# Optimization experiments

Measured on AMD Instinct MI355X. Metric: run time of the kernel, lower is better.

## Reference

```python
"""Hybrid gated-parallel decoder layer (Griffin-style merge of structurally different mixers).

Inputs:
  x   (BATCH, SEQ, D_MODEL) float32  residual stream
  mem (BATCH, MEM_LEN, D_MODEL) float32  fixed memory tokens
  plus per-layer parameters stacked on a leading DEPTH axis.
Output:
  (BATCH, SEQ, D_MODEL) float32 : final RMSNorm of the residual stream after DEPTH layers.

Each layer: h = RMSNorm(x); one combined input projection of h is partitioned into
  [pool input | pool SiLU gate | retention q | k | v | retention SiLU gate |
   memory query | memory SiLU gate | merge gate pool | merge gate ret | merge gate mem].
Branch A: causal multi-scale average pooling (windows 2/4/8/16 on four channel groups,
  cumulative-sum form, minus the token), per-group linear map, per-channel scale.
Branch B: multi-scale retention (per-head decay gamma_h = 1 - 2^(-5-h)), rotary on q/k,
  chunkwise-recurrent form, per-head RMS group norm.
Branch C: 4-head cross-attention into the memory tokens.
Each branch output is multiplied by SiLU(its gate path), projected to D_MODEL, the three
branches are merged with per-channel sigmoid gates, then one output projection and a residual add.
"""
import jax, jax.numpy as jnp
from jax import lax
import numpy as np

D_MODEL = 4096
BATCH = 1
SEQ = 8192
DEPTH = 1

MEM_LEN = 256

POOL_WINDOWS = (2, 4, 8, 16)
POOL_GROUPS = 4
POOL_WIDTH = D_MODEL
POOL_GROUP_DIM = POOL_WIDTH // POOL_GROUPS

RET_QK_DIM = 256
RET_HEADS = D_MODEL // RET_QK_DIM
RET_V_DIM = 2 * RET_QK_DIM
RET_QK_WIDTH = RET_HEADS * RET_QK_DIM
RET_V_WIDTH = RET_HEADS * RET_V_DIM
RET_CHUNK = 128

MEM_HEADS = 4
MEM_WIDTH = D_MODEL
MEM_HEAD_DIM = MEM_WIDTH // MEM_HEADS

ROPE_BASE = 10000.0
NORM_EPS = 1e-6

IN_SPLITS = (POOL_WIDTH, POOL_WIDTH,
             RET_QK_WIDTH, RET_QK_WIDTH, RET_V_WIDTH, RET_V_WIDTH,
             MEM_WIDTH, MEM_WIDTH,
             D_MODEL, D_MODEL, D_MODEL)
IN_WIDTH = sum(IN_SPLITS)
IN_OFFSETS = tuple(int(o) for o in np.cumsum(IN_SPLITS)[:-1])


def rmsnorm(x, g):
    xf = x.astype(jnp.float32)
    y = xf * lax.rsqrt(jnp.mean(xf * xf, axis=-1, keepdims=True) + NORM_EPS)
    return (y * g.astype(jnp.float32)).astype(x.dtype)


def causal_multiscale_pool(u, w_group, scale):
    """u: (B,S,POOL_WIDTH). Trailing-window means (clipped at sequence start) minus token,
    per-group linear map, per-channel scale."""
    B, S, W = u.shape
    uf = u.astype(jnp.float32)
    c = jnp.concatenate([jnp.zeros((B, 1, W), jnp.float32), jnp.cumsum(uf, axis=1)], axis=1)
    c = c.reshape(B, S + 1, POOL_GROUPS, POOL_GROUP_DIM)
    t = jnp.arange(S)
    pooled = []
    for gi, w in enumerate(POOL_WINDOWS):
        cg = c[:, :, gi]
        lo = cg[:, jnp.maximum(t + 1 - w, 0)]
        cnt = jnp.minimum(t + 1, w).astype(jnp.float32)
        pooled.append((cg[:, 1:] - lo) / cnt[None, :, None])
    pooled = jnp.stack(pooled, axis=2)
    mixed = pooled - uf.reshape(B, S, POOL_GROUPS, POOL_GROUP_DIM)
    y = jnp.einsum('bsgd,gde->bsge', mixed, w_group.astype(jnp.float32))
    y = y.reshape(B, S, W) * scale.astype(jnp.float32)
    return y.astype(u.dtype)


def rope(x, pos):
    """x: (B,S,H,d), rotary with half-split layout."""
    half = x.shape[-1] // 2
    inv = ROPE_BASE ** (-jnp.arange(half, dtype=jnp.float32) / half)
    ang = pos[:, None] * inv[None, :]
    cos = jnp.cos(ang)[None, :, None, :]
    sin = jnp.sin(ang)[None, :, None, :]
    xf = x.astype(jnp.float32)
    x1, x2 = xf[..., :half], xf[..., half:]
    return jnp.concatenate([x1 * cos - x2 * sin, x2 * cos + x1 * sin], axis=-1)


def chunkwise_retention(q, k, v):
    """q,k: (B,S,H,dk) float32; v: (B,S,H,dv). Returns (B,S,H,dv) float32.
    o_t = sum_{s<=t} gamma_h^(t-s) (q_t . k_s) v_s, computed chunk by chunk with a carried state."""
    B, S, H, dk = q.shape
    dv = v.shape[-1]
    C = RET_CHUNK
    N = S // C
    lg = jnp.log1p(-(2.0 ** (-5.0 - jnp.arange(H, dtype=jnp.float32))))
    idx = jnp.arange(C, dtype=jnp.float32)
    diff = idx[:, None] - idx[None, :]
    intra = jnp.where(diff >= 0, jnp.exp(jnp.maximum(diff, 0.0)[None] * lg[:, None, None]), 0.0)
    q_decay = jnp.exp((idx + 1.0)[None, :] * lg[:, None])
    k_decay = jnp.exp((C - 1.0 - idx)[None, :] * lg[:, None])
    chunk_decay = jnp.exp(C * lg)

    def to_chunks(a):
        d = a.shape[-1]
        return a.astype(jnp.float32).reshape(B, N, C, H, d).transpose(1, 0, 3, 2, 4)

    def step(state, xs):
        qc, kc, vc = xs
        scores = jnp.einsum('bhid,bhjd->bhij', qc, kc) * intra[None]
        inner = jnp.einsum('bhij,bhje->bhie', scores, vc)
        cross = jnp.einsum('bhid,bhde->bhie', qc * q_decay[None, :, :, None], state)
        new_state = state * chunk_decay[None, :, None, None] + jnp.einsum(
            'bhjd,bhje->bhde', kc * k_decay[None, :, :, None], vc)
        return new_state, inner + cross

    s0 = jnp.zeros((B, H, dk, dv), jnp.float32)
    _, o = lax.scan(step, s0, (to_chunks(q), to_chunks(k), to_chunks(v)))
    return o.transpose(1, 0, 3, 2, 4).reshape(B, S, H, dv)


def memory_cross_attention(qm, km, vm):
    """qm: (B,S,Hm,dm); km, vm: (B,M,Hm,dm)."""
    scores = jnp.einsum('bshd,bmhd->bhsm', qm.astype(jnp.float32), km.astype(jnp.float32))
    p = jax.nn.softmax(scores * (MEM_HEAD_DIM ** -0.5), axis=-1)
    return jnp.einsum('bhsm,bmhd->bshd', p.astype(vm.dtype), vm)


def setup_inputs(seed: int = 0) -> dict:
    key = jax.random.key(seed)
    ks = jax.random.split(key, 16)
    f32 = jnp.float32

    def nrm(k, shape, fan_in):
        return jax.random.normal(k, shape, f32) * (fan_in ** -0.5)

    return {
        "x": jax.random.normal(ks[0], (BATCH, SEQ, D_MODEL), f32),
        "mem": jax.random.normal(ks[1], (BATCH, MEM_LEN, D_MODEL), f32),
        "norm_in": 1.0 + 0.02 * jax.random.normal(ks[2], (DEPTH, D_MODEL), f32),
        "norm_mem": 1.0 + 0.02 * jax.random.normal(ks[3], (DEPTH, D_MODEL), f32),
        "w_in": nrm(ks[4], (DEPTH, D_MODEL, IN_WIDTH), D_MODEL),
        "w_pool_group": nrm(ks[5], (DEPTH, POOL_GROUPS, POOL_GROUP_DIM, POOL_GROUP_DIM), POOL_GROUP_DIM),
        "pool_scale": 1.0 + 0.02 * jax.random.normal(ks[6], (DEPTH, POOL_WIDTH), f32),
        "w_mem_k": nrm(ks[7], (DEPTH, D_MODEL, MEM_WIDTH), D_MODEL),
        "w_mem_v": nrm(ks[8], (DEPTH, D_MODEL, MEM_WIDTH), D_MODEL),
        "w_proj_pool": nrm(ks[9], (DEPTH, POOL_WIDTH, D_MODEL), POOL_WIDTH),
        "w_proj_ret": nrm(ks[10], (DEPTH, RET_V_WIDTH, D_MODEL), RET_V_WIDTH),
        "w_proj_mem": nrm(ks[11], (DEPTH, MEM_WIDTH, D_MODEL), MEM_WIDTH),
        "w_out": nrm(ks[12], (DEPTH, D_MODEL, D_MODEL), D_MODEL),
        "norm_f": 1.0 + 0.02 * jax.random.normal(ks[13], (D_MODEL,), f32),
    }


def reference(x, mem, norm_in, norm_mem, w_in, w_pool_group, pool_scale, w_mem_k, w_mem_v,
              w_proj_pool, w_proj_ret, w_proj_mem, w_out, norm_f):
    B, S, _ = x.shape
    M = mem.shape[1]
    pos = jnp.arange(S, dtype=jnp.float32)
    for l in range(DEPTH):
        h = rmsnorm(x, norm_in[l])
        z = h @ w_in[l]
        (u_pool, g_pool, q, k, v, g_ret, q_mem, g_mem,
         a_pool, a_ret, a_mem) = jnp.split(z, IN_OFFSETS, axis=-1)

        pool_out = causal_multiscale_pool(u_pool, w_pool_group[l], pool_scale[l]) * jax.nn.silu(g_pool)
        branch_pool = pool_out @ w_proj_pool[l]

        qh = rope(q.reshape(B, S, RET_HEADS, RET_QK_DIM), pos)
        kh = rope(k.reshape(B, S, RET_HEADS, RET_QK_DIM), pos) * (RET_QK_DIM ** -0.5)
        vh = v.reshape(B, S, RET_HEADS, RET_V_DIM)
        o = chunkwise_retention(qh, kh, vh)
        o = o * lax.rsqrt(jnp.mean(o * o, axis=-1, keepdims=True) + NORM_EPS)
        ret_out = o.reshape(B, S, RET_V_WIDTH).astype(x.dtype) * jax.nn.silu(g_ret)
        branch_ret = ret_out @ w_proj_ret[l]

        memn = rmsnorm(mem, norm_mem[l])
        km = (memn @ w_mem_k[l]).reshape(B, M, MEM_HEADS, MEM_HEAD_DIM)
        vm = (memn @ w_mem_v[l]).reshape(B, M, MEM_HEADS, MEM_HEAD_DIM)
        mo = memory_cross_attention(q_mem.reshape(B, S, MEM_HEADS, MEM_HEAD_DIM), km, vm)
        mem_out = mo.reshape(B, S, MEM_WIDTH) * jax.nn.silu(g_mem)
        branch_mem = mem_out @ w_proj_mem[l]

        merged = (jax.nn.sigmoid(a_pool) * branch_pool
                  + jax.nn.sigmoid(a_ret) * branch_ret
                  + jax.nn.sigmoid(a_mem) * branch_mem)
        x = x + merged @ w_out[l]
    return rmsnorm(x, norm_f)
```

## Files before the change

### kernel.hip

```cpp
#include <hip/hip_runtime.h>
#include <cstdio>
#include <cstdint>
#ifndef BIG_ALIGN
#define BIG_ALIGN true
#endif
#ifndef BIG_SP2
#define BIG_SP2 true
#endif

#define LAS __attribute__((address_space(3)))
#define GAS __attribute__((address_space(1)))
typedef unsigned short bf16_t;
typedef short bf16x8 __attribute__((ext_vector_type(8)));
typedef float f32x4 __attribute__((ext_vector_type(4)));
typedef float f32x2 __attribute__((ext_vector_type(2)));
typedef unsigned u32x4 __attribute__((ext_vector_type(4)));
typedef unsigned u32x2 __attribute__((ext_vector_type(2)));

constexpr int SEQ = 8192, DM = 4096, MEML = 256, LDZ = 45056;
constexpr int NH = 16, DK = 256, DV = 512, CH = 256, NCH = SEQ / CH;
constexpr int ZO_U = 0, ZO_SGP = 4096, ZO_Q = 8192, ZO_K = 12288, ZO_SGR = 16384, ZO_QM = 24576, ZO_SGM = 28672, ZO_AP = 32768, ZO_AR = 36864, ZO_AM = 40960;
constexpr float NORM_EPS = 1e-6f;
constexpr int NWAVES = 8;

// ... 22 lines not shown
constexpr size_t WS_WK = WS_WG + (size_t)4 * 1024 * 1024 * 2;
constexpr size_t WS_WV = WS_WK + (size_t)DM * DM * 2;
constexpr size_t WS_WPP = WS_WV + (size_t)DM * DM * 2;
constexpr size_t WS_WPR = WS_WPP + (size_t)DM * DM * 2;
constexpr size_t WS_WPM = WS_WPR + (size_t)DM * 8192 * 2;
constexpr size_t WS_WO = WS_WPM + (size_t)DM * DM * 2;
constexpr size_t WS_H = WS_WO + (size_t)DM * DM * 2;
constexpr size_t WS_MEMN = WS_H + (size_t)SEQ * DM * 2;
constexpr size_t WS_ROPE = WS_MEMN + (size_t)MEML * DM * 2;
constexpr size_t WS_Z = WS_ROPE + (size_t)2 * SEQ * 128 * 4;
constexpr size_t WS_VS = WS_Z + (size_t)SEQ * LDZ * 2;
constexpr size_t WS_PQ = WS_VS + (size_t)NH * NCH * 512 * 512 * 2;
constexpr size_t WS_KDT = WS_PQ + (size_t)NH * SEQ * 512 * 2;
constexpr size_t WS_KVT = WS_KDT + (size_t)NH * NCH * 256 * 256 * 2;
constexpr size_t WS_O = WS_KVT + (size_t)NH * NCH * 512 * 256 * 2;
constexpr size_t WS_RETOUT = WS_O + (size_t)SEQ * 8192 * 2;
constexpr size_t WS_MIXED = WS_RETOUT + (size_t)SEQ * 8192 * 2;
constexpr size_t WS_POOLOUT = WS_MIXED + (size_t)SEQ * DM * 2;
constexpr size_t WS_MEMOUT = WS_POOLOUT + (size_t)SEQ * DM * 2;
constexpr size_t WS_KM = WS_MEMOUT + (size_t)SEQ * DM * 2;
constexpr size_t WS_VMT = WS_KM + (size_t)MEML * DM * 2;
constexpr size_t WS_PM = WS_VMT + (size_t)MEML * DM * 2;
constexpr size_t WS_MG = WS_PM + (size_t)4 * SEQ * 256 * 2;
constexpr size_t WS_MERGED = WS_MG + (size_t)SEQ * DM * 4;
constexpr size_t WS_KMP = WS_MERGED + (size_t)SEQ * DM * 2;
constexpr size_t WS_VMTP = WS_KMP + (size_t)8 * MEML * DM * 4;
constexpr size_t WS_END = WS_VMTP + (size_t)8 * MEML * DM * 4;

constexpr int RING_BYTES = 131072;
constexpr int TR_TILE_BYTES = 64 * 65 * 4;
constexpr int LDSCTL_OFF = 8 * TR_TILE_BYTES, MISC_OFF = LDSCTL_OFF + 320;
static_assert(LDSCTL_OFF >= RING_BYTES, "LDS map");
constexpr int LDS_BYTES = 147456;

__device__ __forceinline__ unsigned cvt_pk_bf16(float lo, float hi) { unsigned r; asm volatile("v_cvt_pk_bf16_f32 %0, %1, %2" : "=v"(r) : "v"(lo), "v"(hi)); return r; }
__device__ __forceinline__ float bf_lo(unsigned w) { return __uint_as_float(w << 16); }
__device__ __forceinline__ float bf_hi(unsigned w) { return __uint_as_float(w & 0xffff0000u); }
__device__ __forceinline__ f32x4 bf4_lo(u32x4 g) { return (f32x4){bf_lo(g.x), bf_hi(g.x), bf_lo(g.y), bf_hi(g.y)}; }
__device__ __forceinline__ f32x4 bf4_hi(u32x4 g) { return (f32x4){bf_lo(g.z), bf_hi(g.z), bf_lo(g.w), bf_hi(g.w)}; }
__device__ __forceinline__ u32x4 pack8(f32x4 a, f32x4 b) { u32x4 w; w.x = cvt_pk_bf16(a[0], a[1]); w.y = cvt_pk_bf16(a[2], a[3]); w.z = cvt_pk_bf16(b[0], b[1]); w.w = cvt_pk_bf16(b[2], b[3]); return w; }
__device__ __forceinline__ float sigm(float x) { return __builtin_amdgcn_rcpf(1.0f + __builtin_amdgcn_exp2f(-1.44269504f * x)); }
__device__ __forceinline__ void atomic_addf(float* p, float v) { (void)__hip_atomic_fetch_add(p, v, __ATOMIC_RELAXED, __HIP_MEMORY_SCOPE_AGENT); }
__device__ __forceinline__ int lane_id() { int l = (int)__builtin_amdgcn_mbcnt_hi(~0u, __builtin_amdgcn_mbcnt_lo(~0u, 0u)); asm volatile("" : "+v"(l)); return l; }
__device__ __forceinline__ float shx(float v, int lane, int mask) { return __int_as_float(__builtin_amdgcn_ds_bpermute((lane ^ mask) << 2, __float_as_int(v))); }
__device__ __forceinline__ float wave_sum(float v, int lane) {
#pragma unroll
    for (int o = 1; o < 64; o <<= 1) v += shx(v, lane, o);
    return v;
}

namespace pg8 {
constexpr int BM = 256, BK = 64, HALF = 128, HTB = HALF * BK * 2, STAGE_BYTES = 8 * HTB, NXCD = 8, WGM = 8;
__host__ __device__ __forceinline__ int lds_byte(int r, int c) { const int st = (r >> 4) * 2 + (c >> 5), rr = r & 15, cc = c & 31, ob = rr * 64 + cc * 2; return st * 1024 + (ob ^ (((ob >> 9) & 1) << 5)); }
__host__ __device__ __forceinline__ void stage_rc(int b, int& R, int& C) { const int st = b / 1024, sb = b % 1024, swz = sb ^ (((sb >> 9) & 1) << 5); R = (st >> 1) * 16 + swz / 64; C = (st & 1) * 32 + (swz % 64) / 2; }
__host__ __device__ __forceinline__ int perm32(int rho) { const int n = rho >> 4, i = rho & 15; return 8 * (i >> 2) + 4 * n + (i & 3); }

struct Unit { int pm, pn, b; };

struct StaticOrder {
    int nM, nN, nwg, G, c, wgm;
    __device__ void init(int nM_, int nN_, int G_, int c_, int wgm_ = 8) { nM = nM_; nN = nN_; nwg = nM * nN; G = G_; c = c_; wgm = wgm_; }
    __device__ bool next(int i, Unit& u) const {
        const long L = (long)i * G + c; if (L >= nwg) return false;
        int wgid = (int)L; { const int q = nwg / NXCD, r = nwg % NXCD, xcd = wgid % NXCD, off = wgid / NXCD; wgid = (xcd < r ? xcd * (q + 1) : r * (q + 1) + (xcd - r) * q) + off; }
        const int nig = wgm * nN, gid = wgid / nig, fm = gid * wgm, gsz = (nM - fm) < wgm ? (nM - fm) : wgm;
        u.pm = fm + ((wgid % nig) % gsz); u.pn = (wgid % nig) / gsz; u.b = 0; return true;
    }
    __device__ __forceinline__ void a_ready(const Unit&) const {}
    __device__ __forceinline__ void done(const Unit&) const {}
};
struct BatchOrder {
    int nM, nN, total, G, c;
    __device__ void init(int nb, int nM_, int nN_, int G_, int c_) { nM = nM_; nN = nN_; total = nb * nM * nN; G = G_; c = c_; }
    __device__ bool next(int i, Unit& u) const {
        const int L = i * G + c; if (L >= total) return false;
        u.pn = L % nN; const int t = L / nN; u.pm = t % nM; u.b = t / nM; return true;
    }
    __device__ __forceinline__ void a_ready(const Unit&) const {}
    __device__ __forceinline__ void done(const Unit&) const {}
};
template <int LDA, int LDB, int NT, int A_PM, int A_PN, int A_B, int B_PM, int B_PN, int B_B>
struct Prob {
    const bf16_t* A; const bf16_t* B;
    static constexpr int lda = LDA, ldb = LDB, nt = NT;
    __device__ __forceinline__ const char* a_base(const Unit& u) const { return (const char*)(A + (u.pm * A_PM + u.pn * A_PN + u.b * A_B)); }
    __device__ __forceinline__ const char* b_base(const Unit& u) const { return (const char*)(B + (u.pm * B_PM + u.pn * B_PN + u.b * B_B)); }
};

template <bool ALIGN_EPI = true, bool SP2 = true, class ProbT, class Epi, class Sched>
__device__ __forceinline__ void gemm_phase(LAS unsigned char* lds, const int wid, const ProbT P, const Sched& S, const Epi& E) {
    const int lane = lane_id(), tid = wid * 64 + lane, wr = wid >> 2, wc = wid & 3, fr = lane & 15, fq = lane >> 4;
    constexpr int nt = ProbT::nt;
    unsigned voffA[2], voffB[2];
#pragma unroll
    for (int i = 0; i < 2; ++i) { int R, C; stage_rc(tid * 16 + i * 8192, R, C); const int Rb = Epi::PERM ? ((R & ~31) + perm32(R & 31)) : R;
        voffA[i] = (unsigned)(R * ProbT::lda + C) * 2u; voffB[i] = (unsigned)(Rb * ProbT::ldb + C) * 2u; }
    const size_t kstep = (size_t)(BK * 2);
    constexpr size_t hstepA = (size_t)HALF * ProbT::lda * 2, hstepB = (size_t)HALF * ProbT::ldb * 2;
    const unsigned ldsw = (unsigned)wid * 1024u;
    const int aoff = lds_byte(wr * 64 + fr, fq * 8), boff = lds_byte(wc * 32 + fr, fq * 8);
#define PG8_SA(b, h) (((b) * 2 + (h)) * HTB)
#define PG8_SB(b, h) ((4 + (b) * 2 + (h)) * HTB)
#define PG8_STAGE(bufoff, gbase, voff) do { _Pragma("unroll") for (int _i = 0; _i < 2; ++_i) \
        __builtin_amdgcn_global_load_lds((const unsigned*)((const char*)(gbase) + (voff)[_i]), (LAS unsigned*)(lds + (bufoff) + ldsw + _i * 8192), 16, 0, 0); } while (0)
// ... 60 lines not shown
            PG8_STAGE(PG8_SB(0, 1), b2 + hstepB, voffB);
            PG8_WAIT_V(6); PG8_BAR; PG8_MMA(1, 1, At, B1); PG8_BAR;
            PG8_LDB(B0, 1, 0); PG8_SCHED; PG8_LDA(At, 1, 0); PG8_STAGE(PG8_SA(0, 1), a2 + hstepA, voffA);
            PG8_WAIT_L(8); PG8_BAR; PG8_WAIT_L(0); PG8_MMA(0, 0, At, B0); PG8_BAR; PG8_SCHED;
            PG8_LDB(B1, 1, 1); PG8_STAGE(PG8_SB(1, 0), b3, voffB);
            PG8_BAR; PG8_WAIT_L(0); PG8_MMA(0, 1, At, B1); PG8_BAR;
            PG8_LDA(At, 1, 1); PG8_STAGE(PG8_SA(1, 0), a3, voffA);
            PG8_BAR; PG8_WAIT_L(0); PG8_MMA(1, 0, At, B0); PG8_BAR; PG8_SCHED;
            PG8_STAGE(PG8_SB(1, 1), b3 + hstepB, voffB);
            PG8_WAIT_V(6); PG8_BAR; PG8_MMA(1, 1, At, B1); PG8_BAR;
            }
        }
        if constexpr (ALIGN_EPI) { if (wr == 0) PG8_BAR; }
        E(acc, cur, wr, wc); S.done(cur);
        if (!has_next) break;
#pragma unroll
        for (int a = 0; a < 2; ++a)
#pragma unroll
            for (int b = 0; b < 2; ++b)
#pragma unroll
                for (int m = 0; m < 4; ++m)
#pragma unroll
                    for (int n = 0; n < 2; ++n) acc[a][b][m][n] = (f32x4){0.f, 0.f, 0.f, 0.f};
        cur = nxt; cA = nA; cB = nB; ++ui;
        if constexpr (ALIGN_EPI) { if (wr == 1) PG8_BAR; }
    }
    PG8_WAIT_V(0);
    if constexpr (!ALIGN_EPI) { if (wr == 0) PG8_BAR; }
    PG8_BAR;
#undef PG8_SA
#undef PG8_SB
#undef PG8_STAGE
#undef PG8_LDA
#undef PG8_LDB
#undef PG8_MMA
#undef PG8_WAIT_V
#undef PG8_WAIT_L
#undef PG8_BAR
// ... 130 lines not shown
                for (int bj = 0; bj < 2; ++bj) {
                    const int dd = (lr0 + rg) - (lc + bj * 128);
                    const float g0 = __builtin_amdgcn_exp2f((float)(dd - 7) * lg);
                    f32x4 v0 = acc[ai][bj][m][0], v1 = acc[ai][bj][m][1];
#pragma unroll
                    for (int e = 0; e < 4; ++e) { v0[e] = (dd - e) >= 0 ? v0[e] * (g0 * gp[e]) : 0.f; v1[e] = (dd - 4 - e) >= 0 ? v1[e] * (g0 * gp[4 + e]) : 0.f; }
                    *(u32x4*)(base + (size_t)rg * 512 + bj * 128) = pack8(v0, v1);
                }
                asm volatile("" ::: "memory");
            }
    }
};

struct EpiRetOut {
    static constexpr bool PERM = true;
    bf16_t* O; float* RS;
    __device__ __forceinline__ void operator()(AccRef acc, const Unit& u, int wr, int wc) const {
        const int lane_ = lane_id(), fr = lane_ & 15, fq = lane_ >> 4;
        const int row0 = u.pm * 256 + wr * 64 + fr;
        bf16_t* base = O + (size_t)row0 * 8192 + u.b * 512 + u.pn * 256 + wc * 32 + fq * 8;
#pragma unroll
        for (int ai = 0; ai < 2; ++ai)
#pragma unroll
            for (int m = 0; m < 4; ++m) { const int rg = ROWG(ai, m);
                float s = 0.f;
#pragma unroll
                for (int bj = 0; bj < 2; ++bj) { const f32x4 v0 = acc[ai][bj][m][0], v1 = acc[ai][bj][m][1];
                    s += (v0[0] * v0[0] + v0[1] * v0[1]) + (v0[2] * v0[2] + v0[3] * v0[3]) + (v1[0] * v1[0] + v1[1] * v1[1]) + (v1[2] * v1[2] + v1[3] * v1[3]);
                    *(u32x4*)(base + (size_t)rg * 8192 + bj * 128) = pack8(v0, v1); }
                s += shx(s, lane_, 16); s += shx(s, lane_, 32);
                if (fq == 0) atomic_addf(RS + (size_t)u.b * SEQ + row0 + rg, s);
                asm volatile("" ::: "memory");
            }
    }
};

struct EpiMemS {
    static constexpr bool PERM = true;
    bf16_t* Pm; float* RSm;
    __device__ __forceinline__ void operator()(AccRef acc, const Unit& u, int wr, int wc) const {
        const int lane_ = lane_id(), fr = lane_ & 15, fq = lane_ >> 4;
        const int row0 = u.pm * 256 + wr * 64 + fr;
        bf16_t* base = Pm + ((size_t)u.b * SEQ + row0) * 256 + wc * 32 + fq * 8;
#pragma unroll
        for (int ai = 0; ai < 2; ++ai)
#pragma unroll
            for (int m = 0; m < 4; ++m) { const int rg = ROWG(ai, m);
                float s = 0.f;
// ... 37 lines not shown
        const int row0 = u.pm * 256 + wr * 64 + fr, col0 = u.b * 1024 + u.pn * 256 + wc * 32 + fq * 8;
        f32x4 sc[2][2];
#pragma unroll
        for (int bj = 0; bj < 2; ++bj) { sc[bj][0] = *(const f32x4*)(scale + col0 + bj * 128); sc[bj][1] = *(const f32x4*)(scale + col0 + bj * 128 + 4); }
#pragma unroll
        for (int ai = 0; ai < 2; ++ai)
#pragma unroll
            for (int m = 0; m < 4; ++m) { const int row = row0 + ROWG(ai, m);
#pragma unroll
                for (int bj = 0; bj < 2; ++bj) { const u32x4 g = *(const u32x4*)(Zg + (size_t)row * LDZ + col0 + bj * 128);
                    *(u32x4*)(Out + (size_t)row * DM + col0 + bj * 128) = pack8(acc[ai][bj][m][0] * sc[bj][0] * bf4_lo(g), acc[ai][bj][m][1] * sc[bj][1] * bf4_hi(g)); }
                asm volatile("" ::: "memory"); }
    }
};

template <int STAGE> struct EpiProj {
    static constexpr bool PERM = true;
    const bf16_t* Zg; float* Mg; bf16_t* Merged;
    __device__ __forceinline__ void operator()(AccRef acc, const Unit& u, int wr, int wc) const {
        const int lane_ = lane_id(), fr = lane_ & 15, fq = lane_ >> 4;
        const int row0 = u.pm * 256 + wr * 64 + fr, col0 = u.pn * 256 + wc * 32 + fq * 8;
#pragma unroll
        for (int ai = 0; ai < 2; ++ai)
#pragma unroll
            for (int mp = 0; mp < 2; ++mp) {
                int row[2]; u32x4 g[2][2]; f32x4 p0[2][2], p1[2][2];
#pragma unroll
                for (int k = 0; k < 2; ++k) { row[k] = row0 + ROWG(ai, 2 * mp + k);
#pragma unroll
                    for (int bj = 0; bj < 2; ++bj) { g[k][bj] = *(const u32x4*)(Zg + (size_t)row[k] * LDZ + col0 + bj * 128);
                        if (STAGE > 0) { const float* mp_ = Mg + (size_t)row[k] * DM + col0 + bj * 128; p0[k][bj] = *(const f32x4*)mp_; p1[k][bj] = *(const f32x4*)(mp_ + 4); } } }
#pragma unroll
                for (int k = 0; k < 2; ++k)
#pragma unroll
                    for (int bj = 0; bj < 2; ++bj) { const int m = 2 * mp + k;
                        f32x4 v0 = acc[ai][bj][m][0] * bf4_lo(g[k][bj]), v1 = acc[ai][bj][m][1] * bf4_hi(g[k][bj]);
                        if (STAGE > 0) { v0 += p0[k][bj]; v1 += p1[k][bj]; }
                        float* mq = Mg + (size_t)row[k] * DM + col0 + bj * 128;
                        if (STAGE < 2) { *(f32x4*)mq = v0; *(f32x4*)(mq + 4) = v1; }
                        else *(u32x4*)(Merged + (size_t)row[k] * DM + col0 + bj * 128) = pack8(v0, v1); }
                asm volatile("" ::: "memory"); }
    }
};

struct EpiOutProj {
    static constexpr bool PERM = false;
    const float* x; float* out; float* RSo;
    __device__ __forceinline__ void operator()(AccRef acc, const Unit& u, int wr, int wc) const {
        const int lane_ = lane_id(), fr = lane_ & 15, fq = lane_ >> 4;
        const int row0 = u.pm * 256 + wr * 64 + fr, col0 = u.pn * 256 + wc * 32 + fq * 4;
#pragma unroll
        for (int ai = 0; ai < 2; ++ai)
#pragma unroll
            for (int m = 0; m < 4; ++m) { const int row = row0 + ROWG(ai, m); float s = 0.f;
#pragma unroll
// ... 58 lines not shown
            const unsigned tg = og / nx;
            if (og + 1u == (tg + 1u) * nx) xb_add(&bar[XB_TOPGEN], 1u);
            else XB_SPIN(xb_ld(&bar[XB_TOPGEN]) == tg, bar);
            __builtin_amdgcn_fence(__ATOMIC_ACQUIRE, "agent");
            xb_add(&bar[XB_XGEN(b.x)], 1u);
            asm volatile("s_waitcnt vmcnt(0)" ::: "memory");
        } else {
            XB_SPIN(xb_ld(&bar[XB_XGEN(b.x)]) == gen, bar);
            __builtin_amdgcn_fence(__ATOMIC_ACQUIRE, "agent");
            asm volatile("s_waitcnt vmcnt(0)" ::: "memory");
        }
    }
    __syncthreads();
}

#define LDS_WAIT() asm volatile("s_waitcnt lgkmcnt(0)" ::: "memory")
__device__ __forceinline__ void transpose_item(const float* W, int ldw, int col0, int k0, bf16_t* WT, int ldt, int row0, float scale, LAS float* scr, int lane) {
    const int kr = lane >> 4, n4 = (lane & 15) * 4;
    const float* src = W + (size_t)(k0 + kr) * ldw + col0 + n4;
    f32x4 v[16];
#pragma unroll
    for (int i = 0; i < 16; ++i) v[i] = __builtin_nontemporal_load((const f32x4*)(src + (size_t)(4 * i) * ldw));
#pragma unroll
    for (int i = 0; i < 16; ++i) { LAS float* d = scr + (4 * i + kr) * 65 + n4; d[0] = v[i][0]; d[1] = v[i][1]; d[2] = v[i][2]; d[3] = v[i][3]; }
    LDS_WAIT(); asm volatile("" ::: "memory");
    const int c = lane & 7, nl = lane >> 3;
#pragma unroll
    for (int j = 0; j < 8; ++j) { const int n = nl + 8 * j; const LAS float* q = scr + (8 * c) * 65 + n;
        u32x4 o; o.x = cvt_pk_bf16(q[0 * 65] * scale, q[1 * 65] * scale); o.y = cvt_pk_bf16(q[2 * 65] * scale, q[3 * 65] * scale); o.z = cvt_pk_bf16(q[4 * 65] * scale, q[5 * 65] * scale); o.w = cvt_pk_bf16(q[6 * 65] * scale, q[7 * 65] * scale);
        *(u32x4*)(WT + (size_t)(row0 + n) * ldt + k0 + 8 * c) = o; }
    LDS_WAIT(); asm volatile("" ::: "memory");
// ... 36 lines not shown
        TIDS();
        const float* w_in = args.in[4];
        LAS float* scr = (LAS float*)(lds + wave * TR_TILE_BYTES);
        bf16_t* WtA = WSP(bf16_t, WS_WTA);
        transpose_job(w_in, DM, 53248, 0, 12288, WtA, 0, 1.0f, scr, lane, gw, ngw);
        transpose_job(w_in, DM, 53248, 12288, 4096, WtA, 12288, 0.0625f, scr, lane, gw, ngw);
        transpose_job(w_in, DM, 53248, 16384, 8192, WSP(bf16_t, WS_WTV), 0, 1.0f, scr, lane, gw, ngw);
        transpose_job(w_in, DM, 53248, 24576, 8192, WtA, 16384, 1.0f, scr, lane, gw, ngw);
        transpose_job(w_in, DM, 53248, 32768, 4096, WtA, 24576, 0.03125f, scr, lane, gw, ngw);
        transpose_job(w_in, DM, 53248, 36864, 16384, WtA, 28672, 1.0f, scr, lane, gw, ngw);
#pragma unroll 1
        for (int g = 0; g < 4; ++g) transpose_job(args.in[5] + (size_t)g * 1024 * 1024, 1024, 1024, 0, 1024, WSP(bf16_t, WS_WG) + (size_t)g * 1024 * 1024, 0, 1.0f, scr, lane, gw, ngw);
        transpose_job(args.in[7], DM, DM, 0, DM, WSP(bf16_t, WS_WK), 0, 1.0f, scr, lane, gw, ngw);
        transpose_job(args.in[8], DM, DM, 0, DM, WSP(bf16_t, WS_WV), 0, 1.0f, scr, lane, gw, ngw);
        transpose_job(args.in[9], DM, DM, 0, DM, WSP(bf16_t, WS_WPP), 0, 1.0f, scr, lane, gw, ngw);
        transpose_job(args.in[10], 8192, DM, 0, DM, WSP(bf16_t, WS_WPR), 0, 1.0f, scr, lane, gw, ngw);
        transpose_job(args.in[11], DM, DM, 0, DM, WSP(bf16_t, WS_WPM), 0, 1.0f, scr, lane, gw, ngw);
        transpose_job(args.in[12], DM, DM, 0, DM, WSP(bf16_t, WS_WO), 0, 1.0f, scr, lane, gw, ngw);
        for (int m = gw; m < SEQ + MEML; m += ngw) {
            if (m < SEQ) rms_row_to_bf16(args.in[0] + (size_t)m * DM, args.in[2], WSP(bf16_t, WS_H) + (size_t)m * DM, lane);
            else rms_row_to_bf16(args.in[1] + (size_t)(m - SEQ) * DM, args.in[3], WSP(bf16_t, WS_MEMN) + (size_t)(m - SEQ) * DM, lane);
        }
        float* ropec = WSP(float, WS_ROPE); float* ropes = ropec + (size_t)SEQ * 128;
        for (size_t i = gt; i < (size_t)SEQ * 128; i += ngt) {
            const int pos = (int)(i >> 7), fi = (int)(i & 127);
            const float ang = (float)pos * c_inv[fi];
            const double rev = (double)ang * 0.15915494309189533577; const float fr_ = (float)(rev - __builtin_rint(rev));
            ropec[i] = __builtin_amdgcn_cosf(fr_); ropes[i] = __builtin_amdgcn_sinf(fr_);
        }
    }
    GRID_BAR();
// ... 68 lines not shown
                for (int n = 0; n < NCH; ++n) {
                    *(u32x4*)(st + (size_t)n * 512 * 512) = pack8(s0, s1);
                    const u32x4 v = *(const u32x4*)(kv + (size_t)n * 512 * 256);
                    s0 = s0 * gc + bf4_lo(v); s1 = s1 * gc + bf4_hi(v);
                }
            }
        }
        { Prob<DM, 1024, 16, 256 * DM, 0, 1024, 0, 256 * 1024, 1024 * 1024> p{WSP(bf16_t, WS_MIXED), WSP(bf16_t, WS_WG)}; pg8::BatchOrder S; S.init(4, SEQ / 256, 4, G, bx);
          pg8::EpiPool E{args.in[6], WSP(bf16_t, WS_Z) + ZO_SGP, WSP(bf16_t, WS_POOLOUT)}; gemm_phase(lds, wave, p, S, E); }
        { Prob<LDZ, DM, 16, 256 * LDZ, 0, 1024, 0, 0, 1024> p{WSP(bf16_t, WS_Z) + ZO_QM, WSP(bf16_t, WS_KM)}; pg8::BatchOrder S; S.init(4, SEQ / 256, 1, G, bx);
          pg8::EpiMemS E{WSP(bf16_t, WS_PM), WSP(float, CTL_RSM)}; gemm_phase(lds, wave, p, S, E); }
    }
    GRID_BAR();

    {
        { Prob<512, 512, 8, 256 * 512, 0, SEQ * 512, 512 * 512, 256 * 512, NCH * 512 * 512> p{WSP(bf16_t, WS_PQ), WSP(bf16_t, WS_VS)}; pg8::BatchOrder S; S.init(NH, NCH, 2, G, bx);
        pg8::EpiRetOut E{WSP(bf16_t, WS_O), WSP(float, CTL_RS)}; gemm_phase(lds, wave, p, S, E); }
        { Prob<256, 256, 4, 256 * 256, 0, SEQ * 256, 0, 256 * 256, 1024 * 256> p{WSP(bf16_t, WS_PM), WSP(bf16_t, WS_VMT)}; pg8::BatchOrder S; S.init(4, SEQ / 256, 4, G, bx);
          pg8::EpiMemPV E{WSP(float, CTL_RSM), WSP(bf16_t, WS_Z) + ZO_SGM, WSP(bf16_t, WS_MEMOUT)}; gemm_phase(lds, wave, p, S, E); }
    }
    GRID_BAR();

    {
        TIDS();
        const float* RS = WSP(float, CTL_RS); const bf16_t* Ob = WSP(bf16_t, WS_O); const bf16_t* Z = WSP(bf16_t, WS_Z); bf16_t* RetOut = WSP(bf16_t, WS_RETOUT);
        for (size_t i0 = gt; i0 < (size_t)SEQ * 1024; i0 += 4 * ngt) {
            u32x4 o[4], g[4]; float rs[4];
#pragma unroll
            for (int k = 0; k < 4; ++k) { const size_t i = i0 + k * ngt; if (i < (size_t)SEQ * 1024) { const int c8 = (int)(i & 1023), t = (int)(i >> 10);
                o[k] = *(const u32x4*)(Ob + (size_t)t * 8192 + c8 * 8); g[k] = *(const u32x4*)(Z + (size_t)t * LDZ + ZO_SGR + c8 * 8); rs[k] = RS[(size_t)(c8 >> 6) * SEQ + t]; } }
#pragma unroll
            for (int k = 0; k < 4; ++k) { const size_t i = i0 + k * ngt; if (i < (size_t)SEQ * 1024) { const int c8 = (int)(i & 1023), t = (int)(i >> 10);
                const float rstd = 1.0f / sqrtf(rs[k] * (1.0f / DV) + NORM_EPS);
                *(u32x4*)(RetOut + (size_t)t * 8192 + c8 * 8) = pack8(bf4_lo(o[k]) * rstd * bf4_lo(g[k]), bf4_hi(o[k]) * rstd * bf4_hi(g[k])); } }
        }
    }
    GRID_BAR();

    {
        { Prob<DM, DM, DM / 64, 256 * DM, 0, 0, 0, 256 * DM, 0> p{WSP(bf16_t, WS_POOLOUT), WSP(bf16_t, WS_WPP)}; pg8::StaticOrder S; S.init(SEQ / 256, DM / 256, G, bx);
          pg8::EpiProj<0> E{WSP(bf16_t, WS_Z) + ZO_AP, WSP(float, WS_MG), WSP(bf16_t, WS_MERGED)}; gemm_phase<BIG_ALIGN, BIG_SP2>(lds, wave, p, S, E); }
        { Prob<8192, 8192, 8192 / 64, 256 * 8192, 0, 0, 0, 256 * 8192, 0> p{WSP(bf16_t, WS_RETOUT), WSP(bf16_t, WS_WPR)}; pg8::StaticOrder S; S.init(SEQ / 256, DM / 256, G, bx);
          pg8::EpiProj<1> E{WSP(bf16_t, WS_Z) + ZO_AR, WSP(float, WS_MG), WSP(bf16_t, WS_MERGED)}; gemm_phase<BIG_ALIGN, BIG_SP2>(lds, wave, p, S, E); }
        { Prob<DM, DM, DM / 64, 256 * DM, 0, 0, 0, 256 * DM, 0> p{WSP(bf16_t, WS_MEMOUT), WSP(bf16_t, WS_WPM)}; pg8::StaticOrder S; S.init(SEQ / 256, DM / 256, G, bx);
          pg8::EpiProj<2> E{WSP(bf16_t, WS_Z) + ZO_AM, WSP(float, WS_MG), WSP(bf16_t, WS_MERGED)}; gemm_phase<BIG_ALIGN, BIG_SP2>(lds, wave, p, S, E); }
    }
    GRID_BAR();

    {
        Prob<DM, DM, DM / 64, 256 * DM, 0, 0, 0, 256 * DM, 0> p{WSP(bf16_t, WS_MERGED), WSP(bf16_t, WS_WO)}; pg8::StaticOrder S; S.init(SEQ / 256, DM / 256, G, bx);
        pg8::EpiOutProj E{args.in[0], args.out, WSP(float, CTL_RSO)}; gemm_phase<BIG_ALIGN, BIG_SP2>(lds, wave, p, S, E);
    }
    GRID_BAR();

    {
        TIDS();
        const bool bad = xb_ld(ctl + CW_BAR + XB_TMO) != 0u;
        const float* RSo = WSP(float, CTL_RSO); const float* norm_f = args.in[13]; float* out = args.out;
        const float qn = __builtin_nanf("");
        for (size_t i0 = gt; i0 < (size_t)SEQ * 1024; i0 += 4 * ngt) {
// ... 33 lines not shown
```

Measured before the change: 5.064 ms.

## Fuse three branch projections into one K-concatenated GEMM with gate-ratio rescaling

The pool, retention and memory projections are merged into a single GEMM over a concatenated K dimension. The accumulator is kept across four K-segments and rescaled between them by ratios of the sigmoid merge gates, so the weighted sum comes out in one pass. This removes the fp32 merge-buffer round trips and one grid barrier. The retention RMS-norm scaling is also moved into the same phase, using a per-block LDS row sum instead of global atomics, and it writes a split-K layout. In exchange, dividing by gate values adds reciprocal arithmetic and some numerical risk when a gate is close to zero.

```diff
diff --git a/kernel.hip b/kernel.hip
--- a/kernel.hip
+++ b/kernel.hip
@@ -60,15 +60,14 @@
 constexpr size_t WS_KDT = WS_PQ + (size_t)NH * SEQ * 512 * 2;
 constexpr size_t WS_KVT = WS_KDT + (size_t)NH * NCH * 256 * 256 * 2;
 constexpr size_t WS_O = WS_KVT + (size_t)NH * NCH * 512 * 256 * 2;
-constexpr size_t WS_RETOUT = WS_O + (size_t)SEQ * 8192 * 2;
-constexpr size_t WS_MIXED = WS_RETOUT + (size_t)SEQ * 8192 * 2;
-constexpr size_t WS_POOLOUT = WS_MIXED + (size_t)SEQ * DM * 2;
-constexpr size_t WS_MEMOUT = WS_POOLOUT + (size_t)SEQ * DM * 2;
-constexpr size_t WS_KM = WS_MEMOUT + (size_t)SEQ * DM * 2;
+constexpr size_t WS_PROJA = WS_O + (size_t)SEQ * 8192 * 2;
+constexpr size_t PROJA_SLOT = (size_t)SEQ * DM * 2;
+constexpr size_t WS_POOLOUT = WS_PROJA, WS_RETLO = WS_PROJA + PROJA_SLOT, WS_MEMOUT = WS_PROJA + 3 * PROJA_SLOT;
+constexpr size_t WS_MIXED = WS_PROJA + 4 * PROJA_SLOT;
+constexpr size_t WS_KM = WS_MIXED + (size_t)SEQ * DM * 2;
 constexpr size_t WS_VMT = WS_KM + (size_t)MEML * DM * 2;
 constexpr size_t WS_PM = WS_VMT + (size_t)MEML * DM * 2;
-constexpr size_t WS_MG = WS_PM + (size_t)4 * SEQ * 256 * 2;
-constexpr size_t WS_MERGED = WS_MG + (size_t)SEQ * DM * 4;
+constexpr size_t WS_MERGED = WS_PM + (size_t)4 * SEQ * 256 * 2;
 constexpr size_t WS_KMP = WS_MERGED + (size_t)SEQ * DM * 2;
 constexpr size_t WS_VMTP = WS_KMP + (size_t)8 * MEML * DM * 4;
 constexpr size_t WS_END = WS_VMTP + (size_t)8 * MEML * DM * 4;
@@ -95,13 +94,14 @@
     return v;
 }
 
+#define LDS_WAIT() asm volatile("s_waitcnt lgkmcnt(0)" ::: "memory")
 namespace pg8 {
 constexpr int BM = 256, BK = 64, HALF = 128, HTB = HALF * BK * 2, STAGE_BYTES = 8 * HTB, NXCD = 8, WGM = 8;
 __host__ __device__ __forceinline__ int lds_byte(int r, int c) { const int st = (r >> 4) * 2 + (c >> 5), rr = r & 15, cc = c & 31, ob = rr * 64 + cc * 2; return st * 1024 + (ob ^ (((ob >> 9) & 1) << 5)); }
 __host__ __device__ __forceinline__ void stage_rc(int b, int& R, int& C) { const int st = b / 1024, sb = b % 1024, swz = sb ^ (((sb >> 9) & 1) << 5); R = (st >> 1) * 16 + swz / 64; C = (st & 1) * 32 + (swz % 64) / 2; }
 __host__ __device__ __forceinline__ int perm32(int rho) { const int n = rho >> 4, i = rho & 15; return 8 * (i >> 2) + 4 * n + (i & 3); }
 
-struct Unit { int pm, pn, b; };
+struct Unit { int pm, pn, b, aux; };
 
 struct StaticOrder {
     int nM, nN, nwg, G, c, wgm;
@@ -110,7 +110,7 @@
         const long L = (long)i * G + c; if (L >= nwg) return false;
         int wgid = (int)L; { const int q = nwg / NXCD, r = nwg % NXCD, xcd = wgid % NXCD, off = wgid / NXCD; wgid = (xcd < r ? xcd * (q + 1) : r * (q + 1) + (xcd - r) * q) + off; }
         const int nig = wgm * nN, gid = wgid / nig, fm = gid * wgm, gsz = (nM - fm) < wgm ? (nM - fm) : wgm;
-        u.pm = fm + ((wgid % nig) % gsz); u.pn = (wgid % nig) / gsz; u.b = 0; return true;
+        u.pm = fm + ((wgid % nig) % gsz); u.pn = (wgid % nig) / gsz; u.b = 0; u.aux = 0; return true;
     }
     __device__ __forceinline__ void a_ready(const Unit&) const {}
     __device__ __forceinline__ void done(const Unit&) const {}
@@ -120,8 +120,25 @@
     __device__ void init(int nb, int nM_, int nN_, int G_, int c_) { nM = nM_; nN = nN_; total = nb * nM * nN; G = G_; c = c_; }
     __device__ bool next(int i, Unit& u) const {
         const int L = i * G + c; if (L >= total) return false;
-        u.pn = L % nN; const int t = L / nN; u.pm = t % nM; u.b = t / nM; return true;
-    }
+        u.pn = L % nN; const int t = L / nN; u.pm = t % nM; u.b = t / nM; u.aux = 0; return true;
+    }
+    __device__ __forceinline__ void a_ready(const Unit&) const {}
+    __device__ __forceinline__ void done(const Unit&) const {}
+};
+struct PairOrder {
+    int G, c;
+    __device__ void init(int G_, int c_) { G = G_; c = c_; }
+    __device__ bool next(int i, Unit& u) const {
+        const int q = (i >> 1) * G + c; if (q >= NH * NCH) return false;
+        u.pn = i & 1; u.pm = q % NCH; u.b = q / NCH; u.aux = i >> 1; return true;
+    }
+    __device__ __forceinline__ void a_ready(const Unit&) const {}
+    __device__ __forceinline__ void done(const Unit&) const {}
+};
+struct MergeOrder {
+    StaticOrder T;
+    __device__ void init(int nM_, int nN_, int G_, int c_) { T.init(nM_, nN_, G_, c_); }
+    __device__ bool next(int i, Unit& u) const { if (!T.next(i >> 2, u)) return false; u.b = i & 3; return true; }
     __device__ __forceinline__ void a_ready(const Unit&) const {}
     __device__ __forceinline__ void done(const Unit&) const {}
 };
@@ -133,7 +150,7 @@
     __device__ __forceinline__ const char* b_base(const Unit& u) const { return (const char*)(B + (u.pm * B_PM + u.pn * B_PN + u.b * B_B)); }
 };
 
-template <bool ALIGN_EPI = true, bool SP2 = true, class ProbT, class Epi, class Sched>
+template <bool ALIGN_EPI = true, bool SP2 = true, bool KEEP_ACC = false, class ProbT, class Epi, class Sched>
 __device__ __forceinline__ void gemm_phase(LAS unsigned char* lds, const int wid, const ProbT P, const Sched& S, const Epi& E) {
     const int lane = lane_id(), tid = wid * 64 + lane, wr = wid >> 2, wc = wid & 3, fr = lane & 15, fq = lane >> 4;
     constexpr int nt = ProbT::nt;
@@ -224,6 +241,8 @@
         if constexpr (ALIGN_EPI) { if (wr == 0) PG8_BAR; }
         E(acc, cur, wr, wc); S.done(cur);
         if (!has_next) break;
+        bool reset = true; if constexpr (KEEP_ACC) reset = !E.keep(cur);
+        if (reset) {
 #pragma unroll
         for (int a = 0; a < 2; ++a)
 #pragma unroll
@@ -232,6 +251,7 @@
                 for (int m = 0; m < 4; ++m)
 #pragma unroll
                     for (int n = 0; n < 2; ++n) acc[a][b][m][n] = (f32x4){0.f, 0.f, 0.f, 0.f};
+        }
         cur = nxt; cA = nA; cB = nB; ++ui;
         if constexpr (ALIGN_EPI) { if (wr == 1) PG8_BAR; }
     }
@@ -392,10 +412,10 @@
 
 struct EpiRetOut {
     static constexpr bool PERM = true;
-    bf16_t* O; float* RS;
-    __device__ __forceinline__ void operator()(AccRef acc, const Unit& u, int wr, int wc) const {
-        const int lane_ = lane_id(), fr = lane_ & 15, fq = lane_ >> 4;
-        const int row0 = u.pm * 256 + wr * 64 + fr;
+    bf16_t* O; LAS float* rsq;
+    __device__ __forceinline__ void operator()(AccRef acc, const Unit& u, int wr, int wc) const {
+        const int lane_ = lane_id(), fr = lane_ & 15, fq = lane_ >> 4;
+        const int lrow0 = wr * 64 + fr, row0 = u.pm * 256 + lrow0;
         bf16_t* base = O + (size_t)row0 * 8192 + u.b * 512 + u.pn * 256 + wc * 32 + fq * 8;
 #pragma unroll
         for (int ai = 0; ai < 2; ++ai)
@@ -407,9 +427,10 @@
                     s += (v0[0] * v0[0] + v0[1] * v0[1]) + (v0[2] * v0[2] + v0[3] * v0[3]) + (v1[0] * v1[0] + v1[1] * v1[1]) + (v1[2] * v1[2] + v1[3] * v1[3]);
                     *(u32x4*)(base + (size_t)rg * 8192 + bj * 128) = pack8(v0, v1); }
                 s += shx(s, lane_, 16); s += shx(s, lane_, 32);
-                if (fq == 0) atomic_addf(RS + (size_t)u.b * SEQ + row0 + rg, s);
+                if (fq == 0) (void)__hip_atomic_fetch_add(rsq + u.aux * 256 + lrow0 + rg, s, __ATOMIC_RELAXED, __HIP_MEMORY_SCOPE_WORKGROUP);
                 asm volatile("" ::: "memory");
             }
+        LDS_WAIT();
     }
 };
 
@@ -477,31 +498,34 @@
     }
 };
 
-template <int STAGE> struct EpiProj {
+struct EpiMerge {
     static constexpr bool PERM = true;
-    const bf16_t* Zg; float* Mg; bf16_t* Merged;
-    __device__ __forceinline__ void operator()(AccRef acc, const Unit& u, int wr, int wc) const {
+    const bf16_t* Zg; bf16_t* Merged;
+    __device__ __forceinline__ bool keep(const Unit& u) const { return u.b != 3; }
+    __device__ __forceinline__ void operator()(f32x4 (&acc)[2][2][4][2], const Unit& u, int wr, int wc) const {
+        const int seg = u.b; if (seg == 1) return;
         const int lane_ = lane_id(), fr = lane_ & 15, fq = lane_ >> 4;
         const int row0 = u.pm * 256 + wr * 64 + fr, col0 = u.pn * 256 + wc * 32 + fq * 8;
+        const int onum = seg == 0 ? 0 : (seg == 2 ? 4096 : 8192), oden = seg == 0 ? 4096 : 8192;
 #pragma unroll
         for (int ai = 0; ai < 2; ++ai)
 #pragma unroll
             for (int mp = 0; mp < 2; ++mp) {
-                int row[2]; u32x4 g[2][2]; f32x4 p0[2][2], p1[2][2];
+                int row[2]; u32x4 gn[2][2], gd[2][2];
 #pragma unroll
                 for (int k = 0; k < 2; ++k) { row[k] = row0 + ROWG(ai, 2 * mp + k);
 #pragma unroll
-                    for (int bj = 0; bj < 2; ++bj) { g[k][bj] = *(const u32x4*)(Zg + (size_t)row[k] * LDZ + col0 + bj * 128);
-                        if (STAGE > 0) { const float* mp_ = Mg + (size_t)row[k] * DM + col0 + bj * 128; p0[k][bj] = *(const f32x4*)mp_; p1[k][bj] = *(const f32x4*)(mp_ + 4); } } }
+                    for (int bj = 0; bj < 2; ++bj) { const bf16_t* zp = Zg + (size_t)row[k] * LDZ + col0 + bj * 128; gn[k][bj] = *(const u32x4*)(zp + onum); if (seg != 3) gd[k][bj] = *(const u32x4*)(zp + oden); } }
 #pragma unroll
                 for (int k = 0; k < 2; ++k)
 #pragma unroll
                     for (int bj = 0; bj < 2; ++bj) { const int m = 2 * mp + k;
-                        f32x4 v0 = acc[ai][bj][m][0] * bf4_lo(g[k][bj]), v1 = acc[ai][bj][m][1] * bf4_hi(g[k][bj]);
-                        if (STAGE > 0) { v0 += p0[k][bj]; v1 += p1[k][bj]; }
-                        float* mq = Mg + (size_t)row[k] * DM + col0 + bj * 128;
-                        if (STAGE < 2) { *(f32x4*)mq = v0; *(f32x4*)(mq + 4) = v1; }
-                        else *(u32x4*)(Merged + (size_t)row[k] * DM + col0 + bj * 128) = pack8(v0, v1); }
+                        f32x4 f0 = bf4_lo(gn[k][bj]), f1 = bf4_hi(gn[k][bj]);
+                        if (seg != 3) { const f32x4 d0 = bf4_lo(gd[k][bj]), d1 = bf4_hi(gd[k][bj]);
+#pragma unroll
+                            for (int e = 0; e < 4; ++e) { f0[e] *= __builtin_amdgcn_rcpf(fmaxf(d0[e], 1e-30f)); f1[e] *= __builtin_amdgcn_rcpf(fmaxf(d1[e], 1e-30f)); } }
+                        acc[ai][bj][m][0] *= f0; acc[ai][bj][m][1] *= f1;
+                        if (seg == 3) *(u32x4*)(Merged + (size_t)row[k] * DM + col0 + bj * 128) = pack8(acc[ai][bj][m][0], acc[ai][bj][m][1]); }
                 asm volatile("" ::: "memory"); }
     }
 };
@@ -590,7 +614,6 @@
     __syncthreads();
 }
 
-#define LDS_WAIT() asm volatile("s_waitcnt lgkmcnt(0)" ::: "memory")
 __device__ __forceinline__ void transpose_item(const float* W, int ldw, int col0, int k0, bf16_t* WT, int ldt, int row0, float scale, LAS float* scr, int lane) {
     const int kr = lane >> 4, n4 = (lane & 15) * 4;
     const float* src = W + (size_t)(k0 + kr) * ldw + col0 + n4;
@@ -657,7 +680,8 @@
         transpose_job(args.in[7], DM, DM, 0, DM, WSP(bf16_t, WS_WK), 0, 1.0f, scr, lane, gw, ngw);
         transpose_job(args.in[8], DM, DM, 0, DM, WSP(bf16_t, WS_WV), 0, 1.0f, scr, lane, gw, ngw);
         transpose_job(args.in[9], DM, DM, 0, DM, WSP(bf16_t, WS_WPP), 0, 1.0f, scr, lane, gw, ngw);
-        transpose_job(args.in[10], 8192, DM, 0, DM, WSP(bf16_t, WS_WPR), 0, 1.0f, scr, lane, gw, ngw);
+        transpose_job(args.in[10], DM, DM, 0, DM, WSP(bf16_t, WS_WPR), 0, 1.0f, scr, lane, gw, ngw);
+        transpose_job(args.in[10] + (size_t)DM * DM, DM, DM, 0, DM, WSP(bf16_t, WS_WPR) + (size_t)DM * DM, 0, 1.0f, scr, lane, gw, ngw);
         transpose_job(args.in[11], DM, DM, 0, DM, WSP(bf16_t, WS_WPM), 0, 1.0f, scr, lane, gw, ngw);
         transpose_job(args.in[12], DM, DM, 0, DM, WSP(bf16_t, WS_WO), 0, 1.0f, scr, lane, gw, ngw);
         for (int m = gw; m < SEQ + MEML; m += ngw) {
@@ -756,36 +780,38 @@
     GRID_BAR();
 
     {
-        { Prob<512, 512, 8, 256 * 512, 0, SEQ * 512, 512 * 512, 256 * 512, NCH * 512 * 512> p{WSP(bf16_t, WS_PQ), WSP(bf16_t, WS_VS)}; pg8::BatchOrder S; S.init(NH, NCH, 2, G, bx);
-        pg8::EpiRetOut E{WSP(bf16_t, WS_O), WSP(float, CTL_RS)}; gemm_phase(lds, wave, p, S, E); }
+        LAS float* rsq = (LAS float*)(lds + LDSCTL_OFF + 2048);
+        { TIDS(); for (int i = tid; i < 4 * 256; i += NWAVES * 64) rsq[i] = 0.f; }
+        __syncthreads();
+        { Prob<512, 512, 8, 256 * 512, 0, SEQ * 512, 512 * 512, 256 * 512, NCH * 512 * 512> p{WSP(bf16_t, WS_PQ), WSP(bf16_t, WS_VS)}; pg8::PairOrder S; S.init(G, bx);
+          pg8::EpiRetOut E{WSP(bf16_t, WS_O), rsq}; gemm_phase(lds, wave, p, S, E); }
+        {
+            TIDS();
+            const bf16_t* Ob = WSP(bf16_t, WS_O); const bf16_t* Z = WSP(bf16_t, WS_Z); bf16_t* RetLo = WSP(bf16_t, WS_RETLO);
+#pragma unroll 1
+            for (int slot = 0; slot * G + bx < NH * NCH && slot < 4; ++slot) {
+                const int q = slot * G + bx, pm = q % NCH, h = q / NCH;
+#pragma unroll 1
+                for (int it0 = tid; it0 < 256 * 64; it0 += 4 * NWAVES * 64) {
+                    u32x4 o[4], g[4]; float rs[4];
+#pragma unroll
+                    for (int k = 0; k < 4; ++k) { const int it = it0 + k * NWAVES * 64, row = it >> 6, c8 = it & 63; const size_t t = (size_t)pm * 256 + row;
+                        o[k] = *(const u32x4*)(Ob + t * 8192 + h * 512 + c8 * 8); g[k] = *(const u32x4*)(Z + t * LDZ + ZO_SGR + h * 512 + c8 * 8); rs[k] = rsq[slot * 256 + row]; }
+#pragma unroll
+                    for (int k = 0; k < 4; ++k) { const int it = it0 + k * NWAVES * 64, row = it >> 6, c8 = it & 63; const size_t t = (size_t)pm * 256 + row;
+                        const float rstd = 1.0f / sqrtf(rs[k] * (1.0f / DV) + NORM_EPS);
+                        *(u32x4*)(RetLo + (size_t)(h >> 3) * ((size_t)SEQ * DM) + t * DM + (h & 7) * 512 + c8 * 8) = pack8(bf4_lo(o[k]) * rstd * bf4_lo(g[k]), bf4_hi(o[k]) * rstd * bf4_hi(g[k])); }
+                }
+            }
+        }
         { Prob<256, 256, 4, 256 * 256, 0, SEQ * 256, 0, 256 * 256, 1024 * 256> p{WSP(bf16_t, WS_PM), WSP(bf16_t, WS_VMT)}; pg8::BatchOrder S; S.init(4, SEQ / 256, 4, G, bx);
           pg8::EpiMemPV E{WSP(float, CTL_RSM), WSP(bf16_t, WS_Z) + ZO_SGM, WSP(bf16_t, WS_MEMOUT)}; gemm_phase(lds, wave, p, S, E); }
     }
     GRID_BAR();
 
     {
-        TIDS();
-        const float* RS = WSP(float, CTL_RS); const bf16_t* Ob = WSP(bf16_t, WS_O); const bf16_t* Z = WSP(bf16_t, WS_Z); bf16_t* RetOut = WSP(bf16_t, WS_RETOUT);
-        for (size_t i0 = gt; i0 < (size_t)SEQ * 1024; i0 += 4 * ngt) {
-            u32x4 o[4], g[4]; float rs[4];
-#pragma unroll
-            for (int k = 0; k < 4; ++k) { const size_t i = i0 + k * ngt; if (i < (size_t)SEQ * 1024) { const int c8 = (int)(i & 1023), t = (int)(i >> 10);
-                o[k] = *(const u32x4*)(Ob + (size_t)t * 8192 + c8 * 8); g[k] = *(const u32x4*)(Z + (size_t)t * LDZ + ZO_SGR + c8 * 8); rs[k] = RS[(size_t)(c8 >> 6) * SEQ + t]; } }
-#pragma unroll
-            for (int k = 0; k < 4; ++k) { const size_t i = i0 + k * ngt; if (i < (size_t)SEQ * 1024) { const int c8 = (int)(i & 1023), t = (int)(i >> 10);
-                const float rstd = 1.0f / sqrtf(rs[k] * (1.0f / DV) + NORM_EPS);
-                *(u32x4*)(RetOut + (size_t)t * 8192 + c8 * 8) = pack8(bf4_lo(o[k]) * rstd * bf4_lo(g[k]), bf4_hi(o[k]) * rstd * bf4_hi(g[k])); } }
-        }
-    }
-    GRID_BAR();
-
-    {
-        { Prob<DM, DM, DM / 64, 256 * DM, 0, 0, 0, 256 * DM, 0> p{WSP(bf16_t, WS_POOLOUT), WSP(bf16_t, WS_WPP)}; pg8::StaticOrder S; S.init(SEQ / 256, DM / 256, G, bx);
-          pg8::EpiProj<0> E{WSP(bf16_t, WS_Z) + ZO_AP, WSP(float, WS_MG), WSP(bf16_t, WS_MERGED)}; gemm_phase<BIG_ALIGN, BIG_SP2>(lds, wave, p, S, E); }
-        { Prob<8192, 8192, 8192 / 64, 256 * 8192, 0, 0, 0, 256 * 8192, 0> p{WSP(bf16_t, WS_RETOUT), WSP(bf16_t, WS_WPR)}; pg8::StaticOrder S; S.init(SEQ / 256, DM / 256, G, bx);
-          pg8::EpiProj<1> E{WSP(bf16_t, WS_Z) + ZO_AR, WSP(float, WS_MG), WSP(bf16_t, WS_MERGED)}; gemm_phase<BIG_ALIGN, BIG_SP2>(lds, wave, p, S, E); }
-        { Prob<DM, DM, DM / 64, 256 * DM, 0, 0, 0, 256 * DM, 0> p{WSP(bf16_t, WS_MEMOUT), WSP(bf16_t, WS_WPM)}; pg8::StaticOrder S; S.init(SEQ / 256, DM / 256, G, bx);
-          pg8::EpiProj<2> E{WSP(bf16_t, WS_Z) + ZO_AM, WSP(float, WS_MG), WSP(bf16_t, WS_MERGED)}; gemm_phase<BIG_ALIGN, BIG_SP2>(lds, wave, p, S, E); }
+        Prob<DM, DM, DM / 64, 256 * DM, 0, SEQ * DM, 0, 256 * DM, DM * DM> p{WSP(bf16_t, WS_PROJA), WSP(bf16_t, WS_WPP)}; pg8::MergeOrder S; S.init(SEQ / 256, DM / 256, G, bx);
+        pg8::EpiMerge E{WSP(bf16_t, WS_Z) + ZO_AP, WSP(bf16_t, WS_MERGED)}; gemm_phase<true, true, true>(lds, wave, p, S, E);
     }
     GRID_BAR();
 
```

After: 4.995 ms. No clear change (-1.4%).
